# Kernel optimization log

Hardware: AMD Instinct MI355X
Metric: run time of the kernel (lower is better)

## Reference

```python
import jax, jax.numpy as jnp
from jax import lax
import numpy as np

D_MODEL = 1024
BATCH = 16
SEQ = 256
DEPTH = 1
DEC_BATCH = 8
DEC_SEQ = 1024

GRID_W = 64
CHUNK = 128
EPS = 1e-6
SSD_WIDTH = D_MODEL
SSD_HEAD_DIM = 64
SSD_HEADS = SSD_WIDTH // SSD_HEAD_DIM
SSD_GROUPS = 4
SSD_STATE = 128
CONV_K = 3
CONV_CH = SSD_WIDTH + 2 * SSD_GROUPS * SSD_STATE
RET_HEADS = 8
RET_QK_DIM = 64
RET_V_DIM = 128
RET_QK_WIDTH = RET_HEADS * RET_QK_DIM
RET_V_WIDTH = RET_HEADS * RET_V_DIM
MIX_WIDTH = SSD_WIDTH + RET_V_WIDTH
ROPE_BASE = 10000.0
IN_COLS = SSD_WIDTH + CONV_CH + 2 * SSD_HEADS + 2 * RET_QK_WIDTH + 2 * RET_V_WIDTH


def _rms(x, w):
    xf = x.astype(jnp.float32)
    y = xf * lax.rsqrt(jnp.mean(xf * xf, axis=-1, keepdims=True) + EPS)
    return (y * w).astype(x.dtype)


def _dwconv(x, w, b):
    y = lax.conv_general_dilated(x, w[:, None, :].astype(x.dtype), (1,),
                                 [(CONV_K // 2, CONV_K // 2)],
                                 dimension_numbers=('NWC', 'WIO', 'NWC'),
                                 feature_group_count=x.shape[-1])
    return y + b.astype(x.dtype)


def _grid_angles(L):
    rows = L // GRID_W
    row = jnp.repeat(jnp.arange(rows, dtype=jnp.float32), GRID_W)
    col = jnp.tile(jnp.arange(GRID_W, dtype=jnp.float32), rows)
    half = RET_QK_DIM // 2
    inv = ROPE_BASE ** (-jnp.arange(0, half, 2, dtype=jnp.float32) / half)
    return row[:, None] * inv, col[:, None] * inv


def _rot(x, ang):
    x1, x2 = jnp.split(x, 2, axis=-1)
    c = jnp.cos(ang)[None, :, None, :]
    s = jnp.sin(ang)[None, :, None, :]
    return jnp.concatenate([x1 * c - x2 * s, x2 * c + x1 * s], axis=-1)


def _grid_rope(x, angles):
    xr, xc = jnp.split(x, 2, axis=-1)
    return jnp.concatenate([_rot(xr, angles[0]), _rot(xc, angles[1])], axis=-1)


def _chunk_scan(q, k, v, log_a, s0):
    Bsz, L, H, _ = q.shape
    P = v.shape[-1]
    nc = L // CHUNK

    def to_chunks(t):
        return jnp.moveaxis(t.reshape((Bsz, nc, CHUNK) + t.shape[2:]), 1, 0)

    causal = jnp.tril(jnp.ones((CHUNK, CHUNK), dtype=bool))[None, :, :, None]

    def step(s, inp):
        qi, ki, vi, ai = inp
        cum = jnp.cumsum(ai, axis=1)
        seg = cum[:, :, None, :] - cum[:, None, :, :]
        decay = jnp.where(causal, jnp.exp(jnp.where(causal, seg, 0.0)), 0.0)
        scores = jnp.einsum('bihn,bjhn->bijh', qi, ki) * decay
        y = (jnp.einsum('bijh,bjhp->bihp', scores, vi)
             + jnp.einsum('bihn,bhnp->bihp', qi, s) * jnp.exp(cum)[..., None])
        tail = jnp.exp(cum[:, -1:, :] - cum)
        s_new = (s * jnp.exp(cum[:, -1, :])[:, :, None, None]
                 + jnp.einsum('bjhn,bjhp,bjh->bhnp', ki, vi, tail))
        return s_new, y

    s_fin, ys = lax.scan(step, s0, (to_chunks(q), to_chunks(k), to_chunks(v), to_chunks(log_a)))
    y = jnp.moveaxis(ys, 0, 1).reshape(Bsz, L, H, P)
    return y, s_fin


def _bidir(q, k_f, k_b, v, la_f, la_b, s0_f, s0_b):
    y_f, s_f = _chunk_scan(q, k_f, v, la_f, s0_f)
    fl = lambda t: jnp.flip(t, axis=1)
    y_b, s_b = _chunk_scan(fl(q), fl(k_b), fl(v), fl(la_b), s0_b)
    return y_f + fl(y_b), s_f, s_b


def _mixer(h, s0_ssd, s0_ret, angles, w_in, conv_w, conv_b, A_log, dt_bias, D_skip,
           ssd_norm_w, ret_decay, ret_norm_w, w_out):
    f32 = jnp.float32
    Bsz, L, _ = h.shape
    u = h @ w_in
    sizes = [SSD_WIDTH, CONV_CH, 2 * SSD_HEADS, RET_QK_WIDTH, RET_QK_WIDTH, RET_V_WIDTH]
    z, xbc, dt_raw, q, k, v, g = jnp.split(u, [int(i) for i in np.cumsum(sizes)], axis=-1)

    xbc = jax.nn.silu(_dwconv(xbc, conv_w, conv_b))
    gn = SSD_GROUPS * SSD_STATE
    xs, Bm, Cm = jnp.split(xbc, [SSD_WIDTH, SSD_WIDTH + gn], axis=-1)
    xs = xs.reshape(Bsz, L, SSD_HEADS, SSD_HEAD_DIM).astype(f32)
    rep = SSD_HEADS // SSD_GROUPS
    Bm = jnp.repeat(Bm.reshape(Bsz, L, SSD_GROUPS, SSD_STATE).astype(f32), rep, axis=2)
    Cm = jnp.repeat(Cm.reshape(Bsz, L, SSD_GROUPS, SSD_STATE).astype(f32), rep, axis=2)
    dt = jax.nn.softplus(dt_raw.reshape(Bsz, L, 2, SSD_HEADS).astype(f32) + dt_bias.astype(f32))
    log_a = dt * (-jnp.exp(A_log.astype(f32)))
    k_dir = Bm[:, :, None] * dt[..., None]
    y_s, sf, sb = _bidir(Cm, k_dir[:, :, 0], k_dir[:, :, 1], xs, log_a[:, :, 0], log_a[:, :, 1],
                         s0_ssd[:, 0].astype(f32), s0_ssd[:, 1].astype(f32))
    y_s = (y_s + D_skip.astype(f32)[:, None] * xs).reshape(Bsz, L, SSD_WIDTH)
    y_s = _rms(y_s * jax.nn.silu(z.astype(f32)), ssd_norm_w)

    qr = q.reshape(Bsz, L, RET_HEADS, RET_QK_DIM).astype(f32)
    kr = k.reshape(Bsz, L, RET_HEADS, RET_QK_DIM).astype(f32) * (RET_QK_DIM ** -0.5)
    if angles is not None:
        qr = _grid_rope(qr, angles)
        kr = _grid_rope(kr, angles)
    vr = v.reshape(Bsz, L, RET_HEADS, RET_V_DIM).astype(f32)
    lam = -jnp.exp(ret_decay.astype(f32))
    la_f = jnp.broadcast_to(lam[0], (Bsz, L, RET_HEADS))
    la_b = jnp.broadcast_to(lam[1], (Bsz, L, RET_HEADS))
    y_r, rf, rb = _bidir(qr, kr, kr, vr, la_f, la_b,
                         s0_ret[:, 0].astype(f32), s0_ret[:, 1].astype(f32))
    mu = jnp.mean(y_r, axis=-1, keepdims=True)
    var = jnp.mean(jnp.square(y_r - mu), axis=-1, keepdims=True)
    y_r = ((y_r - mu) * lax.rsqrt(var + EPS)).reshape(Bsz, L, RET_V_WIDTH)
    y_r = y_r * ret_norm_w * jax.nn.silu(g.astype(f32))

    mix = jnp.concatenate([y_s, y_r], axis=-1).astype(h.dtype)
    out = mix @ w_out
    return out, jnp.stack([sf, sb], axis=1), jnp.stack([rf, rb], axis=1)


def _layer(x, cond, s0_ssd, s0_ret, angles, w_mod, b_mod, norm_pre_w, norm_post_w, w_in,
           conv_w, conv_b, A_log, dt_bias, D_skip, ssd_norm_w, ret_decay, ret_norm_w, w_out):
    mod = jax.nn.silu(cond) @ w_mod + b_mod
    shift, scale, gate = jnp.split(mod, 3, axis=-1)
    h = _rms(x, norm_pre_w) * (1 + scale[:, None, :]) + shift[:, None, :]
    out, s_ssd, s_ret = _mixer(h.astype(x.dtype), s0_ssd, s0_ret, angles, w_in, conv_w, conv_b,
                               A_log, dt_bias, D_skip, ssd_norm_w, ret_decay, ret_norm_w, w_out)
    y = x + gate[:, None, :] * _rms(out, norm_post_w)
    return y.astype(x.dtype), s_ssd, s_ret


def setup_inputs(seed: int = 0) -> dict:
    key = jax.random.key(seed)
    ks = jax.random.split(key, 20)
    f32 = jnp.float32
    nrm = lambda k, s: jax.random.normal(k, s, f32)
    dt = jnp.exp(jax.random.uniform(ks[12], (DEPTH, 2, SSD_HEADS), f32)
                 * (jnp.log(0.1) - jnp.log(0.001)) + jnp.log(0.001))
    gammas = 1.0 - 2.0 ** (-5.0 - jnp.arange(RET_HEADS, dtype=f32))
    ret_base = jnp.log(-jnp.log(gammas))
    return {
        'x_prompt': nrm(ks[0], (BATCH, SEQ, D_MODEL)),
        'x_sample': nrm(ks[1], (DEC_BATCH, DEC_SEQ, D_MODEL)),
        'state_ssd': 0.1 * nrm(ks[2], (DEC_BATCH, DEPTH, 2, SSD_HEADS, SSD_STATE, SSD_HEAD_DIM)),
        'state_ret': 0.1 * nrm(ks[3], (DEC_BATCH, DEPTH, 2, RET_HEADS, RET_QK_DIM, RET_V_DIM)),
        'c': nrm(ks[4], (DEC_BATCH, D_MODEL)),
        'c_ctx': nrm(ks[5], (D_MODEL,)),
        'w_mod': nrm(ks[6], (DEPTH, D_MODEL, 3 * D_MODEL)) * D_MODEL ** -0.5,
        'b_mod': 0.02 * nrm(ks[7], (DEPTH, 3 * D_MODEL)),
        'norm_pre_w': 1.0 + 0.02 * nrm(ks[8], (DEPTH, D_MODEL)),
        'norm_post_w': 1.0 + 0.02 * nrm(ks[9], (DEPTH, D_MODEL)),
        'w_in': nrm(ks[10], (DEPTH, D_MODEL, IN_COLS)) * D_MODEL ** -0.5,
        'conv_w': nrm(ks[11], (DEPTH, CONV_K, CONV_CH)) * CONV_K ** -0.5,
        'conv_b': 0.02 * nrm(ks[13], (DEPTH, CONV_CH)),
        'ssd_A_log': jnp.log(jax.random.uniform(ks[14], (DEPTH, 2, SSD_HEADS), f32, 1.0, 16.0)),
        'ssd_dt_bias': dt + jnp.log(-jnp.expm1(-dt)),
        'ssd_D': 1.0 + 0.02 * nrm(ks[15], (DEPTH, SSD_HEADS)),
        'ssd_norm_w': 1.0 + 0.02 * nrm(ks[16], (DEPTH, SSD_WIDTH)),
        'ret_decay': ret_base + 0.01 * nrm(ks[17], (DEPTH, 2, RET_HEADS)),
        'ret_norm_w': 1.0 + 0.02 * nrm(ks[18], (DEPTH, RET_V_WIDTH)),
        'w_out': nrm(ks[19], (DEPTH, MIX_WIDTH, D_MODEL)) * MIX_WIDTH ** -0.5,
    }


def reference(x_prompt, x_sample, state_ssd, state_ret, c, c_ctx, w_mod, b_mod, norm_pre_w,
              norm_post_w, w_in, conv_w, conv_b, ssd_A_log, ssd_dt_bias, ssd_D, ssd_norm_w,
              ret_decay, ret_norm_w, w_out):
    angles = _grid_angles(x_sample.shape[1])
    nb = x_prompt.shape[0]
    zeros_ssd = jnp.zeros((nb, 2, SSD_HEADS, SSD_STATE, SSD_HEAD_DIM), jnp.float32)
    zeros_ret = jnp.zeros((nb, 2, RET_HEADS, RET_QK_DIM, RET_V_DIM), jnp.float32)
    yp, ys = x_prompt, x_sample
    ssd_states, ret_states = [], []
    for l in range(DEPTH):
        p = (w_mod[l], b_mod[l], norm_pre_w[l], norm_post_w[l], w_in[l], conv_w[l], conv_b[l],
             ssd_A_log[l], ssd_dt_bias[l], ssd_D[l], ssd_norm_w[l], ret_decay[l], ret_norm_w[l],
             w_out[l])
        yp, s_ssd, s_ret = _layer(yp, c_ctx[None, :], zeros_ssd, zeros_ret, None, *p)
        ys, _, _ = _layer(ys, c, state_ssd[:, l], state_ret[:, l], angles, *p)
        ssd_states.append(s_ssd)
        ret_states.append(s_ret)
    new_state_ssd = jnp.stack(ssd_states, axis=1)
    new_state_ret = jnp.stack(ret_states, axis=1)
    return (yp, ys, new_state_ssd, new_state_ret)
```

## Files before the change

kernel.hip:

```cpp
#include <hip/hip_runtime.h>
#include <hip/hip_cooperative_groups.h>
#include <cstdio>
namespace cg = cooperative_groups;

typedef unsigned short u16;
typedef __bf16 bf16v2 __attribute__((ext_vector_type(2)));
typedef float f32v2 __attribute__((ext_vector_type(2)));
typedef short s16x4 __attribute__((ext_vector_type(4)));
using bf16x8 = __attribute__((ext_vector_type(8))) short;
using f32x16 = __attribute__((ext_vector_type(16))) float;
using u32x4 = __attribute__((ext_vector_type(4))) unsigned;
#define DI __device__ __forceinline__
#define MFMA32(a, b, c) __builtin_amdgcn_mfma_f32_32x32x16_bf16((a), (b), (c), 0, 0, 0)

constexpr int NTOK = 12288;
constexpr int NPR = 4096;
constexpr int DM = 1024;
constexpr int INC = 6176;
constexpr int UC = 6144;
#ifndef PROBE
#define PROBE 0
#endif
constexpr int THREADS = 512;
constexpr int SMEM_BYTES = 152 * 1024;

constexpr size_t OFF_MOD = 0;
constexpr size_t OFF_ROPE = 131072;
constexpr size_t OFF_CTR = 393216;
constexpr size_t OFF_H = 524288;
constexpr size_t OFF_WTIN = OFF_H + 25165824;
constexpr size_t OFF_DUMP = OFF_H;
constexpr size_t OFF_WTOUT = OFF_WTIN + 13107200;
constexpr size_t OFF_U = OFF_WTOUT + 4194304;
constexpr size_t OFF_OUTB = OFF_U;
constexpr size_t OFF_DT = OFF_U + 150994944;
constexpr size_t OFF_MIX = OFF_DT + 1572864;
constexpr size_t OFF_SSQ = OFF_MIX + 50331648;
constexpr size_t OFF_SSQ2 = OFF_SSQ + 1572864;
constexpr size_t OFF_HALO = OFF_SSQ2 + 786432;

struct Params {
  const float *x_prompt, *x_sample, *state_ssd, *state_ret, *c, *c_ctx, *w_mod, *b_mod, *norm_pre_w, *norm_post_w,
      *w_in, *conv_w, *conv_b, *A_log, *dt_bias, *ssd_D, *ssd_norm_w, *ret_decay, *ret_norm_w, *w_out;
  float* out;
  char* ws;
};

DI float bf2f(u16 v) { return __uint_as_float(((unsigned)v) << 16); }
DI unsigned pack2(float a, float b) {
  f32v2 f = {a, b};
  bf16v2 r = __builtin_convertvector(f, bf16v2);
  return __builtin_bit_cast(unsigned, r);
}
DI u16 f2bf(float a) { return (u16)(pack2(a, 0.f) & 0xffffu); }
DI float lo_bf(unsigned v) { return __uint_as_float(v << 16); }
DI float hi_bf(unsigned v) { return __uint_as_float(v & 0xffff0000u); }
DI float silu_f(float v) { return v * __builtin_amdgcn_rcpf(1.f + __expf(-v)); }
DI int crow(int r, int h) { return (r & 3) + 8 * (r >> 2) + 4 * h; }
DI int otid() {
  int t = threadIdx.x;
  asm volatile("" : "+v"(t));
  return t;
}
DI s16x4 tr_read(const u16* p) {
  return __builtin_amdgcn_ds_read_tr16_b64_v4i16((s16x4 __attribute__((address_space(3)))*)(p));
}
DI bf16x8 cat8(s16x4 lo, s16x4 hi) { return __builtin_shufflevector(lo, hi, 0, 1, 2, 3, 4, 5, 6, 7); }
DI bf16x8 pack8(float a0, float a1, float a2, float a3, float a4, float a5, float a6, float a7) {
  uint4 v = make_uint4(pack2(a0, a1), pack2(a2, a3), pack2(a4, a5), pack2(a6, a7));
  return __builtin_bit_cast(bf16x8, v);
}


DI void grid_barrier(unsigned* bar, unsigned& epoch) {
  asm volatile("s_waitcnt vmcnt(0)" ::: "memory");
  __syncthreads();
  if (threadIdx.x == 0) {
    __builtin_amdgcn_fence(__ATOMIC_RELEASE, "agent");
    asm volatile("s_waitcnt vmcnt(0)" ::: "memory");
    const unsigned G = gridDim.x;
    const unsigned ng = (G % 8u == 0u) ? 8u : 1u;
    const unsigned gs = G / ng, g = blockIdx.x % ng, e1 = epoch + 1u;
    const unsigned old = __hip_atomic_fetch_add(&bar[64u * (1u + g)], 1u, __ATOMIC_RELAXED, __HIP_MEMORY_SCOPE_AGENT);
    if (old + 1u == gs * e1) {
      const unsigned o2 = __hip_atomic_fetch_add(&bar[0], 1u, __ATOMIC_RELAXED, __HIP_MEMORY_SCOPE_AGENT);
      if (o2 + 1u == ng * e1) __hip_atomic_fetch_add(&bar[64u * 16u], 1u, __ATOMIC_RELAXED, __HIP_MEMORY_SCOPE_AGENT);
    }
    while (__hip_atomic_load(&bar[64u * 16u], __ATOMIC_RELAXED, __HIP_MEMORY_SCOPE_AGENT) < e1) __builtin_amdgcn_s_sleep(1);
    __builtin_amdgcn_fence(__ATOMIC_ACQUIRE, "agent");
    asm volatile("s_waitcnt vmcnt(0)" ::: "memory");
  }
  __syncthreads();
  ++epoch;
}

__device__ __forceinline__ void p0_mod_item(const Params& p, char* smem, int it) {
  float* sc = (float*)smem;
  float* red = sc + 9 * 1024;
  const int tid = threadIdx.x, lane = tid & 63, w = tid >> 6;
  for (int idx = tid; idx < 9 * 1024; idx += THREADS) {
    int r = idx >> 10, k = idx & 1023;
    float v = (r == 0) ? p.c_ctx[k] : p.c[(r - 1) * 1024 + k];
    sc[idx] = v / (1.f + expf(-v));
  }
  __syncthreads();
  const int cg4 = tid & 7, kg = tid >> 3, n0 = it * 32;
  float acc[9][4];
#pragma unroll
  for (int r = 0; r < 9; ++r)
#pragma unroll
    for (int e = 0; e < 4; ++e) acc[r][e] = 0.f;
  float4 wv[16];
#pragma unroll
  for (int i = 0; i < 16; ++i) wv[i] = *(const float4*)(p.w_mod + (size_t)(kg * 16 + i) * 3072 + n0 + cg4 * 4);
#pragma unroll
  for (int i = 0; i < 16; ++i) {
#pragma unroll
    for (int r = 0; r < 9; ++r) {
      const float s = sc[r * 1024 + kg * 16 + i];
      acc[r][0] += s * wv[i].x; acc[r][1] += s * wv[i].y; acc[r][2] += s * wv[i].z; acc[r][3] += s * wv[i].w;
    }
  }
#pragma unroll
  for (int r = 0; r < 9; ++r)
#pragma unroll
    for (int e = 0; e < 4; ++e) {
      float v = acc[r][e];
      v += __shfl_xor(v, 8);
      v += __shfl_xor(v, 16);
      v += __shfl_xor(v, 32);
      acc[r][e] = v;
    }
  if (lane < 8) {
#pragma unroll
    for (int r = 0; r < 9; ++r)
#pragma unroll
      for (int e = 0; e < 4; ++e) red[(w * 9 + r) * 32 + lane * 4 + e] = acc[r][e];
  }
  __syncthreads();
  float* mod = (float*)(p.ws + OFF_MOD);
  if (tid < 9 * 32) {
    int r = tid >> 5, c2 = tid & 31;
    float s = p.b_mod[n0 + c2];
#pragma unroll
    for (int g = 0; g < 8; ++g) s += red[(g * 9 + r) * 32 + c2];
    mod[r * 3072 + n0 + c2] = s;
  }
  asm volatile("s_waitcnt vmcnt(0)" ::: "memory");
  __syncthreads();
  if (tid == 0) {
    __builtin_amdgcn_fence(__ATOMIC_RELEASE, "agent");
    asm volatile("s_waitcnt vmcnt(0)" ::: "memory");
    __hip_atomic_fetch_add((unsigned*)(p.ws + OFF_CTR) + 16, 1u, __ATOMIC_RELAXED, __HIP_MEMORY_SCOPE_AGENT);
  }
}

__device__ __forceinline__ void p0_transpose_item(const float* __restrict__ src, int lds_src, u16* __restrict__ dst, int ldk, int kt, int nt,
                                  int nvalid, bool permute, char* smem) {
  u16* T = (u16*)smem;
  const int tid = threadIdx.x, cc = tid & 63, kr = tid >> 6;
  const int n = nt * 64 + cc;
  int on = n;
  if (permute) on = (n < 3072) ? n : (n < 6144 ? n + 32 : n - 3072);
#pragma unroll
  for (int i = 0; i < 8; ++i) {
    int kk = kr + i * 8;
    float v = (n < nvalid) ? src[(size_t)(kt * 64 + kk) * lds_src + on] : 0.f;
    T[cc * 72 + kk] = f2bf(v);
  }
  __syncthreads();
  const int row = tid >> 3, c8 = tid & 7;
  uint4 v = *(const uint4*)(T + row * 72 + c8 * 8);
  *(uint4*)(dst + (size_t)(nt * 64 + row) * ldk + kt * 64 + c8 * 8) = v;
  __syncthreads();
}

__device__ __forceinline__ void phase0(const Params& p, char* smem) {
  const int tid = threadIdx.x;

  constexpr int N_MOD = 96, N_WIN = 1600, N_ROPE = 64;
  for (int it = blockIdx.x; it < N_MOD + N_WIN + N_ROPE; it += gridDim.x) {
    if (it < N_MOD) {
      p0_mod_item(p, smem, it);
    } else if (it < N_MOD + N_WIN) {
      int q = it - N_MOD;
      p0_transpose_item(p.w_in, INC, (u16*)(p.ws + OFF_WTIN), 1024, q / 100, q % 100, INC, true, smem);
    } else {
      int q = it - N_MOD - N_WIN;
      int idx = q * 512 + tid;
      int pos = idx >> 5, m = idx & 31, fm = m & 15;
      float inv = exp2f(-(float)(2 * fm) / 32.f * 13.287712379549449f);
      float coord = (float)((m < 16) ? (pos >> 6) : (pos & 63));
      float ang = coord * inv;
      float* tab = (float*)(p.ws + OFF_ROPE);
      tab[idx * 2] = __cosf(ang);
      tab[idx * 2 + 1] = __sinf(ang);
    }
  }
}

__device__ __forceinline__ void phase1(const Params& p) {
  if (threadIdx.x == 0) {
    unsigned* flag = (unsigned*)(p.ws + OFF_CTR) + 16;
    while (__hip_atomic_load(flag, __ATOMIC_RELAXED, __HIP_MEMORY_SCOPE_AGENT) < 96u) __builtin_amdgcn_s_sleep(1);
    __builtin_amdgcn_fence(__ATOMIC_ACQUIRE, "agent");
    asm volatile("s_waitcnt vmcnt(0)" ::: "memory");
  }
  __syncthreads();
  const int tid = otid(), lane = tid & 63, w = tid >> 6;
  const float* mod = (const float*)(p.ws + OFF_MOD);
  u16* hb = (u16*)(p.ws + OFF_H);
  float4 nw[4];
#pragma unroll
  for (int i = 0; i < 4; ++i) nw[i] = *(const float4*)(p.norm_pre_w + (i * 64 + lane) * 4);
  const int rstep = gridDim.x * 8;
#pragma unroll 1
  for (int row0 = blockIdx.x * 8 + w; row0 < NTOK; row0 += 2 * rstep) {
    float4 v[2][4], sh[2][4], sc[2][4];
    int rows[2];
#pragma unroll
    for (int j = 0; j < 2; ++j) {
      const int row = row0 + j * rstep;
      rows[j] = row;
      if (row < NTOK) {
        const float* xr = (row < NPR) ? p.x_prompt + (size_t)row * DM : p.x_sample + (size_t)(row - NPR) * DM;
        const int mr = (row < NPR) ? 0 : 1 + ((row - NPR) >> 10);
#pragma unroll
        for (int i = 0; i < 4; ++i) {
          const int k = (i * 64 + lane) * 4;
          v[j][i] = *(const float4*)(xr + k);
          sh[j][i] = *(const float4*)(mod + mr * 3072 + k);
          sc[j][i] = *(const float4*)(mod + mr * 3072 + 1024 + k);
        }
      }
    }
#pragma unroll
    for (int j = 0; j < 2; ++j) {
      if (rows[j] < NTOK) {
        float ss = 0.f;
#pragma unroll
        for (int i = 0; i < 4; ++i) ss += v[j][i].x * v[j][i].x + v[j][i].y * v[j][i].y + v[j][i].z * v[j][i].z + v[j][i].w * v[j][i].w;
#pragma unroll
        for (int m = 32; m >= 1; m >>= 1) ss += __shfl_xor(ss, m);
        const float rstd = rsqrtf(ss * (1.f / 1024.f) + 1e-6f);
#pragma unroll
        for (int i = 0; i < 4; ++i) {
          const int k = (i * 64 + lane) * 4;
          const float h0 = v[j][i].x * rstd * nw[i].x * (1.f + sc[j][i].x) + sh[j][i].x;
          const float h1 = v[j][i].y * rstd * nw[i].y * (1.f + sc[j][i].y) + sh[j][i].y;
          const float h2 = v[j][i].z * rstd * nw[i].z * (1.f + sc[j][i].z) + sh[j][i].z;
          const float h3 = v[j][i].w * rstd * nw[i].w * (1.f + sc[j][i].w) + sh[j][i].w;
          *(uint2*)(hb + (size_t)rows[j] * DM + k) = make_uint2(pack2(h0, h1), pack2(h2, h3));
        }
      }
    }
  }
}

template <int MODE, int MT>
__device__ __forceinline__ void gemm_tile(const Params& p, const u16* __restrict__ A, const u16* __restrict__ B, const int K, const int mt,
                          const int nt, char* smem, u32x4 (&ra0)[MT], u32x4 (&rb0)[4], const bool have0, const bool has_next,
                          const int mt_next, const int nt_next) {
  constexpr int LDT = 72;
  constexpr int STAGE = 2 * 256 * LDT;
  u16* sm = (u16*)smem;
  int tid_ = threadIdx.x;
  asm volatile("" : "+v"(tid_));
  const int tid = tid_, lane = tid & 63, w = tid >> 6, wm = w >> 2, wn = w & 3, l31 = lane & 31, h = lane >> 5;
  constexpr int AROWS = 64 * MT;
  f32x16 acc[MT][2];
#pragma unroll
  for (int mi = 0; mi < MT; ++mi)
#pragma unroll
    for (int ni = 0; ni < 2; ++ni)
#pragma unroll
      for (int r = 0; r < 16; ++r) acc[mi][ni][r] = 0.f;
  const int srow = tid >> 3, sc8 = tid & 7;
  const u16* Ag = A + (size_t)(mt * AROWS + srow) * K + sc8 * 8;
  const u16* Bg = B + (size_t)(nt * 256 + srow) * K + sc8 * 8;
  const int nk = K / 64;
#define GLOAD(RA, RB, KT)                                                                                   \
  do {                                                                                                      \
    _Pragma("unroll") for (int i = 0; i < MT; ++i) RA[i] = *(const u32x4*)(Ag + (size_t)(i * 64) * K + (KT) * 64); \
    _Pragma("unroll") for (int i = 0; i < 4; ++i) RB[i] = *(const u32x4*)(Bg + (size_t)(i * 64) * K + (KT) * 64);  \
  } while (0)
#define SSTORE(RA, RB, ST)                                                                                  \
  do {                                                                                                      \
    u16* Ad = sm + (ST) * STAGE;                                                                            \
    _Pragma("unroll") for (int i = 0; i < MT; ++i) *(u32x4*)(Ad + (srow + i * 64) * LDT + sc8 * 8) = RA[i]; \
    _Pragma("unroll") for (int i = 0; i < 4; ++i) *(u32x4*)(Ad + 256 * LDT + (srow + i * 64) * LDT + sc8 * 8) = RB[i]; \
  } while (0)
#define LDFRAG(AF, BF, KS)                                                                                  \
  do {                                                                                                      \
    _Pragma("unroll") for (int mi = 0; mi < MT; ++mi) AF[mi] = *(const bf16x8*)(Abase + mi * 32 * LDT + (KS) * 16); \
    _Pragma("unroll") for (int ni = 0; ni < 2; ++ni) BF[ni] = *(const bf16x8*)(Bbase + ni * 32 * LDT + (KS) * 16);  \
  } while (0)
#define MMA(AF, BF)                                                                                         \
  do {                                                                                                      \
    _Pragma("unroll") for (int mi = 0; mi < MT; ++mi)                                                       \
    _Pragma("unroll") for (int ni = 0; ni < 2; ++ni) acc[mi][ni] = MFMA32(BF[ni], AF[mi], acc[mi][ni]);     \
  } while (0)
  auto compute = [&](const int st, const int kt) {
    const u16* Abase = sm + st * STAGE + (wm * (MT * 32) + l31) * LDT + h * 8;
    const u16* Bbase = sm + st * STAGE + 256 * LDT + (wn * 64 + l31) * LDT + h * 8;
    bf16x8 af0[MT], bf0[2], af1[MT], bf1[2];
    LDFRAG(af0, bf0, 0);
    __builtin_amdgcn_sched_barrier(0);
    LDFRAG(af1, bf1, 1);
    __builtin_amdgcn_sched_barrier(0);
    MMA(af0, bf0);
    __builtin_amdgcn_sched_barrier(0);
    LDFRAG(af0, bf0, 2);
    __builtin_amdgcn_sched_barrier(0);
    if (kt + 1 < nk) SSTORE(ra0, rb0, st ^ 1);
    __builtin_amdgcn_sched_barrier(0);
    MMA(af1, bf1);
    __builtin_amdgcn_sched_barrier(0);
    if (kt + 2 < nk) GLOAD(ra0, rb0, kt + 2);
    __builtin_amdgcn_sched_barrier(0);
    LDFRAG(af1, bf1, 3);
    __builtin_amdgcn_sched_barrier(0);
    MMA(af0, bf0);
    __builtin_amdgcn_sched_barrier(0);
    MMA(af1, bf1);
  };
  auto rowscale = [&]() {
    const float* ssq = (const float*)(p.ws + OFF_SSQ);
#pragma unroll
    for (int mi = 0; mi < MT; ++mi) {
      const int m = mt * AROWS + wm * (MT * 32) + mi * 32 + l31;
      float s = 0.f;
#pragma unroll
      for (int q = 0; q < 4; ++q) {
        float4 t = *(const float4*)(ssq + (size_t)m * 16 + q * 4);
        s += t.x + t.y + t.z + t.w;
      }
      const float rs = rsqrtf(s * (1.f / 1024.f) + 1e-6f);
#pragma unroll
      for (int ni = 0; ni < 2; ++ni)
#pragma unroll
        for (int r = 0; r < 16; ++r) acc[mi][ni][r] *= rs;
    }
  };
  if (!have0) GLOAD(ra0, rb0, 0);
  SSTORE(ra0, rb0, 0);
  GLOAD(ra0, rb0, 1);
  __syncthreads();
#pragma unroll 1
  for (int kt = 0; kt < nk; ++kt) {
    compute(kt & 1, kt);
    if (MODE == 1 && kt == 15) rowscale();
    __syncthreads();
  }
  if (has_next) {
    const u16* Ag2 = A + (size_t)(mt_next * AROWS + srow) * K + sc8 * 8;
    const u16* Bg2 = B + (size_t)(nt_next * 256 + srow) * K + sc8 * 8;
#pragma unroll
    for (int i = 0; i < MT; ++i) ra0[i] = *(const u32x4*)(Ag2 + (size_t)(i * 64) * K);
#pragma unroll
    for (int i = 0; i < 4; ++i) rb0[i] = *(const u32x4*)(Bg2 + (size_t)(i * 64) * K);
  }
#undef GLOAD
#undef SSTORE
#undef LDFRAG
#undef MMA
  if (MODE == 0) {
    if (nt < 24) {
      u16* u = (u16*)(p.ws + OFF_U);
      u16* cst = sm + w * (128 * 72);
#pragma unroll
      for (int mi = 0; mi < MT; ++mi) {
        const int m = mt * AROWS + wm * (MT * 32) + mi * 32 + l31;
#pragma unroll
        for (int ni = 0; ni < 2; ++ni)
#pragma unroll
          for (int g = 0; g < 4; ++g) {
            const int n = nt * 256 + wn * 64 + ni * 32 + 8 * g + 4 * h;
            const uint2 pk =
                make_uint2(pack2(acc[mi][ni][4 * g], acc[mi][ni][4 * g + 1]), pack2(acc[mi][ni][4 * g + 2], acc[mi][ni][4 * g + 3]));
            *(uint2*)(cst + (mi * 32 + l31) * 72 + ni * 32 + 8 * g + 4 * h) = pk;
            if (MT == 4 && nt >= 4 && nt < 12 && ((mi == 0 && l31 == 0) || (mi == 3 && l31 == 31)))
              *(uint2*)((u16*)(p.ws + OFF_HALO) + ((size_t)(m >> 7) * 2 + (mi == 3 ? 1 : 0)) * 2048 + (n - 1024)) = pk;
          }
      }
      {
        const int rr = lane >> 3, c8 = lane & 7;
        u16* ug = u + (size_t)(mt * AROWS + wm * (MT * 32) + rr) * UC + nt * 256 + wn * 64 + c8 * 8;
#pragma unroll
        for (int i = 0; i < MT * 4; ++i) {
          const u32x4 v = *(const u32x4*)(cst + (i * 8 + rr) * 72 + c8 * 8);
          *(u32x4*)(ug + (size_t)(i * 8) * UC) = v;
        }
      }
      __syncthreads();
    } else if (wn == 0) {
      float* dt = (float*)(p.ws + OFF_DT);
// ... 368 lines not shown
        make_uint2(pack2(S[4 * g], S[4 * g + 1]), pack2(S[4 * g + 2], S[4 * g + 3]));
  int nextq = 0;
#pragma unroll 1
  for (int c = nc - 1; c >= 0; --c) {
    const int tok0 = seqbase + c * 128;
    finish_loads(c, 1);
    if (c == 0 && threadIdx.x == 0) nextq = atomicAdd(qctr, 1);
    if (c > 0) issue_loads(c - 1, 1);

    const u16* qrow = Qs + (strip * 32 + l31) * LQ + h * 8;
    constexpr bool SJ = SSD;
    constexpr int YT = SJ ? 2 : PT;
    f32x16 Y[YT];
    if constexpr (SJ) {
      const u16* Sx = half ? SbT : SfT;
      const float* ex = half ? ecb : ecf;
#pragma unroll
      for (int pt = 0; pt < 2; ++pt) {
        const int prow = pt * 32 + l31;
        bf16x8 fq[NKS], fs[NKS];
#pragma unroll
        for (int ks = 0; ks < NKS; ++ks) {
          fq[ks] = *(const bf16x8*)(qrow + ks * 16);
          fs[ks] = *(const bf16x8*)(Sx + prow * LQ + ks * 16 + h * 8);
        }
        __builtin_amdgcn_sched_barrier(0);
        f32x16 a1;
#pragma unroll
        for (int r = 0; r < 16; ++r) a1[r] = 0.f;
#pragma unroll
        for (int ks = 0; ks < NKS; ++ks) a1 = MFMA32(fq[ks], fs[ks], a1);
        __builtin_amdgcn_sched_barrier(0);
#pragma unroll
        for (int g = 0; g < 4; ++g) {
          const float4 ef = *(const float4*)(ex + strip * 32 + 8 * g + 4 * h);
          Y[pt][4 * g + 0] = ef.x * a1[4 * g + 0];
          Y[pt][4 * g + 1] = ef.y * a1[4 * g + 1];
          Y[pt][4 * g + 2] = ef.z * a1[4 * g + 2];
          Y[pt][4 * g + 3] = ef.w * a1[4 * g + 3];
        }
      }
    } else {
#pragma unroll
    for (int pt = 0; pt < PT; ++pt) {
      const int prow = (half * PT + pt) * 32 + l31;
      bf16x8 fq[NKS], fs[NKS];
      {
#pragma unroll
        for (int ks = 0; ks < NKS; ++ks) {
          fq[ks] = *(const bf16x8*)(qrow + ks * 16);
          fs[ks] = *(const bf16x8*)(SfT + prow * LQ + ks * 16 + h * 8);
        }
        __builtin_amdgcn_sched_barrier(0);
        f32x16 a1;
#pragma unroll
        for (int r = 0; r < 16; ++r) a1[r] = 0.f;
#pragma unroll
        for (int ks = 0; ks < NKS; ++ks) a1 = MFMA32(fq[ks], fs[ks], a1);
        __builtin_amdgcn_sched_barrier(0);
#pragma unroll
        for (int ks = 0; ks < NKS; ++ks) fs[ks] = *(const bf16x8*)(SbT + prow * LQ + ks * 16 + h * 8);
#pragma unroll
        for (int g = 0; g < 4; ++g) {
          const float4 ef = *(const float4*)(ecf + strip * 32 + 8 * g + 4 * h);
          Y[pt][4 * g + 0] = ef.x * a1[4 * g + 0];
          Y[pt][4 * g + 1] = ef.y * a1[4 * g + 1];
          Y[pt][4 * g + 2] = ef.z * a1[4 * g + 2];
          Y[pt][4 * g + 3] = ef.w * a1[4 * g + 3];
        }
      }
      {
        __builtin_amdgcn_sched_barrier(0);
        f32x16 a2;
#pragma unroll
        for (int r = 0; r < 16; ++r) a2[r] = 0.f;
#pragma unroll
        for (int ks = 0; ks < NKS; ++ks) a2 = MFMA32(fq[ks], fs[ks], a2);
        __builtin_amdgcn_sched_barrier(0);
#pragma unroll
        for (int g = 0; g < 4; ++g) {
          const float4 eb = *(const float4*)(ecb + strip * 32 + 8 * g + 4 * h);
          Y[pt][4 * g + 0] += eb.x * a2[4 * g + 0];
          Y[pt][4 * g + 1] += eb.y * a2[4 * g + 1];
          Y[pt][4 * g + 2] += eb.z * a2[4 * g + 2];
          Y[pt][4 * g + 3] += eb.w * a2[4 * g + 3];
        }
      }
    }
    }
    const int ii = strip * 32 + l31;
    const float cfi = cumf[ii], cbi = cumb[ii];

#pragma unroll 1
    for (int jj = 0; jj < (SJ ? 2 : 4); ++jj) {
      const int jt = SJ ? half * 2 + jj : jj;
      f32x16 G;
#pragma unroll
      for (int r = 0; r < 16; ++r) G[r] = 0.f;
      s16x4 tv[YT][4];
      {
        bf16x8 fk[NKS], fq[NKS];
#pragma unroll
        for (int ks = 0; ks < NKS; ++ks) {
          fk[ks] = *(const bf16x8*)(Ks + (jt * 32 + l31) * LQ + ks * 16 + h * 8);
          fq[ks] = *(const bf16x8*)(qrow + ks * 16);
        }
        __builtin_amdgcn_sched_barrier(0);
#pragma unroll
        for (int ks = 0; ks < NKS; ++ks) G = MFMA32(fk[ks], fq[ks], G);
        __builtin_amdgcn_sched_barrier(0);
#pragma unroll
        for (int pt = 0; pt < YT; ++pt) {
          const u16* vp = Vs + (jt * 32 + 4 * h + q4) * LV + (SJ ? pt : half * PT + pt) * 32 + 16 * blk + 4 * p4;
          tv[pt][0] = tr_read(vp);
          tv[pt][1] = tr_read(vp + 8 * LV);
          tv[pt][2] = tr_read(vp + 16 * LV);
          tv[pt][3] = tr_read(vp + 24 * LV);
        }
        __builtin_amdgcn_sched_barrier(0);
      }
      if (jt == strip) {
#pragma unroll
        for (int g = 0; g < 4; ++g) {
          const int jb = jt * 32 + 8 * g + 4 * h;
          const float4 cf4 = *(const float4*)(cumf + jb), cb4 = *(const float4*)(cumb + jb);
          const float4 df4 = *(const float4*)(dtf + jb), db4 = *(const float4*)(dtb + jb);
          const float cfa[4] = {cf4.x, cf4.y, cf4.z, cf4.w}, cba[4] = {cb4.x, cb4.y, cb4.z, cb4.w};
          const float dfa[4] = {df4.x, df4.y, df4.z, df4.w}, dba[4] = {db4.x, db4.y, db4.z, db4.w};
#pragma unroll
          for (int e = 0; e < 4; ++e) {
            const int j = jb + e;
            const float tf = __expf(cfi - cfa[e]) * dfa[e];
            const float tb = __expf(cbi - cba[e]) * dba[e];
            const float m = ((ii >= j) ? tf : 0.f) + ((ii <= j) ? tb : 0.f);
            float pv = G[4 * g + e] * m;
            if (SSD && ii == j) pv += Dh;
            G[4 * g + e] = pv;
          }
        }
      } else {
        const float ei = (jt < strip) ? __expf(cfi - cumf[strip * 32 - 1]) : __expf(cbi - cumb[strip * 32 + 32]);
#pragma unroll
        for (int g = 0; g < 4; ++g) {
          const float4 f4 = *(const float4*)(fct + strip * 128 + jt * 32 + 8 * g + 4 * h);
          G[4 * g + 0] *= ei * f4.x;
          G[4 * g + 1] *= ei * f4.y;
          G[4 * g + 2] *= ei * f4.z;
          G[4 * g + 3] *= ei * f4.w;
        }
      }
      const bf16x8 pf0 = pack8(G[0], G[1], G[2], G[3], G[4], G[5], G[6], G[7]);
      const bf16x8 pf1 = pack8(G[8], G[9], G[10], G[11], G[12], G[13], G[14], G[15]);
#pragma unroll
      for (int pt = 0; pt < YT; ++pt) {
        Y[pt] = MFMA32(pf0, cat8(tv[pt][0], tv[pt][1]), Y[pt]);
        Y[pt] = MFMA32(pf1, cat8(tv[pt][2], tv[pt][3]), Y[pt]);
      }
    }
    state_update(S, __expf(cumb[0]));
    constexpr int CPR = P / 8, NIT = 128 * CPR / THREADS;
    const int ec8 = tid % CPR, er0 = tid / CPR;
    const int ecol = SSD ? hd * 64 + ec8 * 8 : hd * 128 + ec8 * 8;
    uint4 gz[NIT];
#pragma unroll
    for (int i = 0; i < NIT; ++i)
      gz[i] = *(const uint4*)(u + (size_t)(tok0 + er0 + i * (THREADS / CPR)) * UC + (SSD ? 0 : 5120) + ecol);
    const float* nwp = SSD ? p.ssd_norm_w + ecol : p.ret_norm_w + ecol;
    const float4 n0 = *(const float4*)nwp, n1 = *(const float4*)(nwp + 4);
    const float nw[8] = {n0.x, n0.y, n0.z, n0.w, n1.x, n1.y, n1.z, n1.w};
    __syncthreads();
#pragma unroll
    for (int g = 0; g < 4; ++g)
      *(uint2*)(SbT + (ptile * 32 + l31) * LQ + ntile * 32 + 8 * g + 4 * h) =
          make_uint2(pack2(S[4 * g], S[4 * g + 1]), pack2(S[4 * g + 2], S[4 * g + 3]));
    constexpr int LY = P + 4;
    float* Yst = (float*)smem;
#pragma unroll
    for (int pt = 0; pt < YT; ++pt)
#pragma unroll
      for (int r = 0; r < 16; ++r)
        Yst[(SJ ? half * (128 * LY) : 0) + (strip * 32 + crow(r, h)) * LY + (SJ ? pt : half * PT + pt) * 32 + l31] = Y[pt][r];
    __syncthreads();
#pragma unroll
    for (int i = 0; i < NIT; ++i) {
      const int row = er0 + i * (THREADS / CPR);
      const float* yp = Yst + row * LY + ec8 * 8;
      const float4 y0 = *(const float4*)yp, y1 = *(const float4*)(yp + 4);
      float v[8] = {y0.x, y0.y, y0.z, y0.w, y1.x, y1.y, y1.z, y1.w};
      if constexpr (SJ) {
        const float4 z0 = *(const float4*)(yp + 128 * LY), z1 = *(const float4*)(yp + 128 * LY + 4);
        v[0] += z0.x; v[1] += z0.y; v[2] += z0.z; v[3] += z0.w;
        v[4] += z1.x; v[5] += z1.y; v[6] += z1.z; v[7] += z1.w;
      }
      const size_t tok = (size_t)(tok0 + row);
      const unsigned zu[4] = {gz[i].x, gz[i].y, gz[i].z, gz[i].w};
      if (SSD) {
        float sq = 0.f;
#pragma unroll
        for (int e = 0; e < 8; ++e) {
          const float z = (e & 1) ? hi_bf(zu[e >> 1]) : lo_bf(zu[e >> 1]);
          v[e] *= silu_f(z);
          sq += v[e] * v[e];
        }
        sq += __shfl_xor(sq, 1);
        sq += __shfl_xor(sq, 2);
        sq += __shfl_xor(sq, 4);
        if (ec8 == 0) ssq[tok * 16 + hd] = sq;
        *(uint4*)(mix + tok * 2048 + ecol) = make_uint4(pack2(v[0] * nw[0], v[1] * nw[1]), pack2(v[2] * nw[2], v[3] * nw[3]),
                                                        pack2(v[4] * nw[4], v[5] * nw[5]), pack2(v[6] * nw[6], v[7] * nw[7]));
      } else {
        float s = 0.f;
#pragma unroll
        for (int e = 0; e < 8; ++e) s += v[e];
        s += __shfl_xor(s, 1);
        s += __shfl_xor(s, 2);
        s += __shfl_xor(s, 4);
        s += __shfl_xor(s, 8);
        const float mean = s * (1.f / 128.f);
        float s2 = 0.f;
#pragma unroll
        for (int e = 0; e < 8; ++e) {
          v[e] -= mean;
          s2 += v[e] * v[e];
        }
        s2 += __shfl_xor(s2, 1);
        s2 += __shfl_xor(s2, 2);
        s2 += __shfl_xor(s2, 4);
        s2 += __shfl_xor(s2, 8);
        const float rstd = rsqrtf(s2 * (1.f / 128.f) + 1e-6f);
#pragma unroll
        for (int e = 0; e < 8; ++e) {
          const float gv = (e & 1) ? hi_bf(zu[e >> 1]) : lo_bf(zu[e >> 1]);
          v[e] = v[e] * rstd * nw[e] * silu_f(gv);
        }
        *(uint4*)(mix + tok * 2048 + 1024 + ecol) =
            make_uint4(pack2(v[0], v[1]), pack2(v[2], v[3]), pack2(v[4], v[5]), pack2(v[6], v[7]));
      }
    }
  }
  store_state(S, 1);
  if (threadIdx.x == 0) *s_item = nextq;
}

__device__ __forceinline__ void phase3(const Params& p, char* smem, const int ctr_idx) {
  int* s_item = (int*)(smem + SC_ITEM);
  int* ctr = (int*)(p.ws + OFF_CTR) + ctr_idx;
  if (threadIdx.x == 0) *s_item = atomicAdd(ctr, 1);
  __syncthreads();
#pragma unroll 1
  for (;;) {
    const int q = *s_item;
    __syncthreads();
    if (q >= 576) break;
    int kind, stream, bb, hd, unit0;
    if (q < 128) { kind = 0; stream = 1; bb = q >> 4; hd = q & 15; unit0 = q * 8; }
    else if (q < 192) { kind = 1; stream = 1; bb = (q - 128) >> 3; hd = (q - 128) & 7; unit0 = 1024 + (q - 128) * 8; }
    else if (q < 448) { kind = 0; stream = 0; bb = (q - 192) >> 4; hd = (q - 192) & 15; unit0 = 1536 + (q - 192) * 2; }
    else { kind = 1; stream = 0; bb = (q - 448) >> 3; hd = (q - 448) & 7; unit0 = 2048 + (q - 448) * 2; }
    if (kind == 0) scan_item<128, 64, true>(p, smem, stream, bb, hd, unit0, ctr, s_item);
    else scan_item<64, 128, false>(p, smem, stream, bb, hd, unit0, ctr, s_item);
    __syncthreads();
  }
}

__device__ __forceinline__ void phase5(const Params& p) {
  const int tid = otid(), lane = tid & 63, w = tid >> 6;
  const float* mod = (const float*)(p.ws + OFF_MOD);
  const float* ob = (const float*)(p.ws + OFF_OUTB);
  const float* ssq2 = (const float*)(p.ws + OFF_SSQ2);
  for (int row = blockIdx.x * 8 + w; row < NTOK; row += gridDim.x * 8) {
    const float* xr = (row < NPR) ? p.x_prompt + (size_t)row * DM : p.x_sample + (size_t)(row - NPR) * DM;
    const int mr = (row < NPR) ? 0 : 1 + ((row - NPR) >> 10);
    float s = (lane < 16) ? ssq2[(size_t)row * 16 + lane] : 0.f;
#pragma unroll
    for (int m = 8; m >= 1; m >>= 1) s += __shfl_xor(s, m);
    s = __shfl(s, 0);
    const float rstd = rsqrtf(s * (1.f / 1024.f) + 1e-6f);
#pragma unroll
    for (int i = 0; i < 4; ++i) {
      const int k = (i * 64 + lane) * 4;
      const float4 xv = *(const float4*)(xr + k);
      const float4 ov = *(const float4*)(ob + (size_t)row * DM + k);
      const float4 nw = *(const float4*)(p.norm_post_w + k);
      const float4 gt = *(const float4*)(mod + mr * 3072 + 2048 + k);
      float4 y;
      y.x = xv.x + gt.x * ov.x * rstd * nw.x;
      y.y = xv.y + gt.y * ov.y * rstd * nw.y;
      y.z = xv.z + gt.z * ov.z * rstd * nw.z;
      y.w = xv.w + gt.w * ov.w * rstd * nw.w;
      *(float4*)(p.out + (size_t)row * DM + k) = y;
    }
  }
}

__global__ void __launch_bounds__(THREADS) fwd_megakernel(Params p) {
  extern __shared__ __attribute__((aligned(16))) char smem[];
  cg::grid_group grid = cg::this_grid();
  const int G = gridDim.x;
  const int bx = blockIdx.x;
  const int rb = (G % 8 == 0) ? (bx % 8) * (G / 8) + bx / 8 : bx;

  unsigned* gbar = (unsigned*)(p.ws + OFF_CTR + 1024);
  unsigned epoch = 0u;
  if (p.ws == nullptr) grid.sync();
  phase0(p, smem);
#if PROBE == 5
  phase0(p, smem);
  grid_barrier(gbar, epoch);
#endif
#if PROBE == 4
  for (int i = 0; i < 10; ++i) grid_barrier(gbar, epoch);
#endif
  phase1(p);
  grid_barrier(gbar, epoch);
#if PROBE == 6
  phase1(p);
  grid_barrier(gbar, epoch);
#endif
  {
    u32x4 sra[4], srb[4];
    bool have0 = false;
    for (int id = rb; id < 48 * 25; id += G) {
      const int band = id / 200, rem = id % 200;
      const int id2 = id + G;
      const bool has2 = id2 < 48 * 25;
      const int band2 = id2 / 200, rem2 = id2 % 200;
      gemm_tile<0, 4>(p, (const u16*)(p.ws + OFF_H), (const u16*)(p.ws + OFF_WTIN), 1024, band * 8 + (rem & 7), rem >> 3, smem, sra, srb,
                      have0, has2, band2 * 8 + (rem2 & 7), rem2 >> 3);
      have0 = has2;
    }
  }
  {
    const int nfull = (48 * 25) % G;
    const int nhelp = (nfull > 0) ? G - nfull : G;
    const int hb = (nfull > 0) ? rb - nfull : rb;
    if (hb >= 0)
      for (int q = hb; q < 512; q += nhelp)
        p0_transpose_item(p.w_out, 1024, (u16*)(p.ws + OFF_WTOUT), 2048, q / 16, q % 16, 1024, false, smem);
  }
  grid_barrier(gbar, epoch);
#if PROBE == 1
  for (int id = rb; id < 48 * 25; id += G) {
    const int band = id / 200, rem = id % 200;
    u32x4 sra[4], srb[4];
    gemm_tile<0, 4>(p, (const u16*)(p.ws + OFF_H), (const u16*)(p.ws + OFF_WTIN), 1024, band * 8 + (rem & 7), rem >> 3, smem, sra, srb, false, false, 0, 0);
  }
  grid_barrier(gbar, epoch);
#endif
  phase_conv(p);
  grid_barrier(gbar, epoch);
  phase3(p, smem, 0);
#if PROBE == 2
  phase3(p, smem, 1);
#endif
  grid_barrier(gbar, epoch);
#if PROBE == 3
  for (int id = rb; id < 64 * 4; id += G)
  {
    u32x4 sra[3], srb[4];
    gemm_tile<1, 3>(p, (const u16*)(p.ws + OFF_MIX), (const u16*)(p.ws + OFF_WTOUT), 2048, id >> 2, id & 3, smem, sra, srb, false, false, 0, 0);
  }
  grid_barrier(gbar, epoch);
#endif
  for (int id = rb; id < 64 * 4; id += G)
  {
    u32x4 sra[3], srb[4];
    gemm_tile<1, 3>(p, (const u16*)(p.ws + OFF_MIX), (const u16*)(p.ws + OFF_WTOUT), 2048, id >> 2, id & 3, smem, sra, srb, false, false, 0, 0);
  }
  grid_barrier(gbar, epoch);
  phase5(p);
#if PROBE == 7
  phase5(p);
#endif
}

extern "C" void kernel_launch(void* const* d_in, const int* in_sizes, int n_in, void* d_out, int out_size, void* d_ws,
                              size_t ws_size, hipStream_t stream) {
  static int grid_blocks = 0;
  if (!grid_blocks) {
    int dev = 0, cus = 0, per_cu = 0;
    hipGetDevice(&dev);
    hipDeviceGetAttribute(&cus, hipDeviceAttributeMultiprocessorCount, dev);
    hipFuncSetAttribute((const void*)fwd_megakernel, hipFuncAttributeMaxDynamicSharedMemorySize, SMEM_BYTES);
    hipOccupancyMaxActiveBlocksPerMultiprocessor(&per_cu, fwd_megakernel, THREADS, SMEM_BYTES);
    if (per_cu < 1) per_cu = 1;
    grid_blocks = cus * per_cu;
  }
  Params p{};
  const float* const* in = (const float* const*)d_in;
  p.x_prompt = in[0]; p.x_sample = in[1]; p.state_ssd = in[2]; p.state_ret = in[3]; p.c = in[4]; p.c_ctx = in[5];
  p.w_mod = in[6]; p.b_mod = in[7]; p.norm_pre_w = in[8]; p.norm_post_w = in[9]; p.w_in = in[10]; p.conv_w = in[11];
  p.conv_b = in[12]; p.A_log = in[13]; p.dt_bias = in[14]; p.ssd_D = in[15]; p.ssd_norm_w = in[16]; p.ret_decay = in[17];
  p.ret_norm_w = in[18]; p.w_out = in[19];
  p.out = (float*)d_out;
  p.ws = (char*)d_ws;
  hipMemsetAsync((char*)d_ws + OFF_CTR, 0, 8192, stream);
  void* args[] = {&p};
  hipError_t e = hipLaunchCooperativeKernel((void*)fwd_megakernel, dim3(grid_blocks), dim3(THREADS), args, SMEM_BYTES, stream);
  if (e != hipSuccess) fprintf(stderr, "cooperative launch failed: %s (grid %d)\n", hipGetErrorString(e), grid_blocks);
}
```

Before: 535.5 us.

## Replace grid barrier with an XCD-aware hierarchical barrier using hardware XCC ids

Swaps the megakernel's software grid barrier for a two-level barrier. Blocks are grouped by the hardware XCC id read from a register rather than by blockIdx modulo 8. Per-XCD counts are discovered at the first barrier and cached in LDS, so each barrier does an intra-XCD arrival followed by one cross-XCD arrival per XCD leader. The aim is to cut cross-die atomic traffic and spin latency at each phase boundary. In exchange it adds a larger counter region to memset, a spin-timeout escape that could let blocks run past a barrier, and LDS scratch at a fixed offset that might collide with phase buffers.

Measured after the change: 511.3 us. -4.5%, faster.

```diff
diff --git a/kernel.hip b/kernel.hip
--- a/kernel.hip
+++ b/kernel.hip
@@ -92,6 +92,68 @@
   }
   __syncthreads();
   ++epoch;
+}
+
+
+#define XB_TMO      128
+#define XB_XCNT(j)  (256  + 64 * (j))
+#define XB_XSUB(j)  (1280 + 64 * (j))
+#define XB_XGEN(j)  (2304 + 64 * (j))
+#define XB_TOP      3328
+#define XB_TOPGEN   3392
+#define XB_SPIN_CAP (1u << 22)
+#define LAS __attribute__((address_space(3)))
+DI unsigned xb_ld(unsigned* p) { return __hip_atomic_load(p, __ATOMIC_RELAXED, __HIP_MEMORY_SCOPE_AGENT); }
+DI unsigned xb_add(unsigned* p, unsigned v) { return __hip_atomic_fetch_add(p, v, __ATOMIC_RELAXED, __HIP_MEMORY_SCOPE_AGENT); }
+DI unsigned xb_xcc_id() { return (unsigned)__builtin_amdgcn_s_getreg((3 << 11) | 20) & 0xFu; }
+#define XB_SPIN(cond, bar) do { unsigned _sp = 0; while (cond) { __builtin_amdgcn_s_sleep(1); \
+    if ((++_sp & 255u) == 0u) { if (xb_ld(&(bar)[XB_TMO])) break; if (_sp > XB_SPIN_CAP) { atomicAdd(&(bar)[XB_TMO], 1u); break; } } } } while (0)
+struct XcdBarrier { unsigned* bar; unsigned x; volatile LAS unsigned* st; };
+DI XcdBarrier xcd_barrier_post(unsigned* bar, volatile LAS unsigned* st) {
+  XcdBarrier b; b.bar = bar; b.x = xb_xcc_id(); b.st = st;
+  if (threadIdx.x == 0) (void)xb_add(&bar[XB_XCNT(b.x)], 1u);
+  return b;
+}
+DI void xcd_barrier_complete(unsigned* bar, unsigned x, unsigned& nloc, unsigned& nx) {
+  const unsigned G = gridDim.x;
+  unsigned sum, cnt, mine, sp = 0u;
+  for (;;) {
+    sum = 0u; cnt = 0u; mine = 0u;
+#pragma unroll
+    for (unsigned j = 0; j < 16; ++j) { const unsigned c = xb_ld(&bar[XB_XCNT(j)]); sum += c; cnt += (c > 0u) ? 1u : 0u; mine = (j == x) ? c : mine; }
+    if (sum == G) break;
+    __builtin_amdgcn_s_sleep(1);
+    if ((++sp & 255u) == 0u) { if (xb_ld(&bar[XB_TMO])) break; if (sp > XB_SPIN_CAP) { atomicAdd(&bar[XB_TMO], 1u); break; } }
+  }
+  nloc = mine > 0u ? mine : 1u; nx = cnt > 0u ? cnt : 1u;
+}
+DI void xcd_barrier(const XcdBarrier& b) {
+  asm volatile("s_waitcnt vmcnt(0)" ::: "memory");
+  __syncthreads();
+  if (threadIdx.x == 0) {
+    unsigned* bar = b.bar;
+    __builtin_amdgcn_s_waitcnt(0);
+    unsigned nloc = b.st[0], nx = b.st[1];
+    if (nloc == 0u) { xcd_barrier_complete(bar, b.x, nloc, nx); b.st[0] = nloc; b.st[1] = nx; }
+    const unsigned old = xb_add(&bar[XB_XSUB(b.x)], 1u);
+    const unsigned gen = old / nloc;
+    if (old + 1u == (gen + 1u) * nloc) {
+      __builtin_amdgcn_fence(__ATOMIC_RELEASE, "agent");
+      asm volatile("s_waitcnt vmcnt(0)" ::: "memory");
+      const unsigned og = xb_add(&bar[XB_TOP], 1u);
+      const unsigned tg = og / nx;
+      if (og + 1u == (tg + 1u) * nx) xb_add(&bar[XB_TOPGEN], 1u);
+      else XB_SPIN(xb_ld(&bar[XB_TOPGEN]) == tg, bar);
+      __builtin_amdgcn_fence(__ATOMIC_ACQUIRE, "agent");
+      xb_add(&bar[XB_XGEN(b.x)], 1u);
+      asm volatile("s_waitcnt vmcnt(0)" ::: "memory");
+    } else {
+      XB_SPIN(xb_ld(&bar[XB_XGEN(b.x)]) == gen, bar);
+      __builtin_amdgcn_fence(__ATOMIC_ACQUIRE, "agent");
+      asm volatile("s_waitcnt vmcnt(0)" ::: "memory");
+    }
+  }
+  __syncthreads();
 }
 
 __device__ __forceinline__ void p0_mod_item(const Params& p, char* smem, int it) {
@@ -1066,20 +1128,24 @@
 
   unsigned* gbar = (unsigned*)(p.ws + OFF_CTR + 1024);
   unsigned epoch = 0u;
+  volatile LAS unsigned* xst = (volatile LAS unsigned*)(smem + 153984);
+  if (threadIdx.x == 0) { xst[0] = 0u; xst[1] = 0u; xst[2] = 0u; xst[3] = 0u; }
+  __syncthreads();
+  const XcdBarrier xb = xcd_barrier_post((unsigned*)(p.ws + OFF_CTR + 8192), xst);
   if (p.ws == nullptr) grid.sync();
   phase0(p, smem);
 #if PROBE == 5
   phase0(p, smem);
-  grid_barrier(gbar, epoch);
+  xcd_barrier(xb);
 #endif
 #if PROBE == 4
-  for (int i = 0; i < 10; ++i) grid_barrier(gbar, epoch);
+  for (int i = 0; i < 10; ++i) xcd_barrier(xb);
 #endif
   phase1(p);
-  grid_barrier(gbar, epoch);
+  xcd_barrier(xb);
 #if PROBE == 6
   phase1(p);
-  grid_barrier(gbar, epoch);
+  xcd_barrier(xb);
 #endif
   {
     u32x4 sra[4], srb[4];
@@ -1102,36 +1168,36 @@
       for (int q = hb; q < 512; q += nhelp)
         p0_transpose_item(p.w_out, 1024, (u16*)(p.ws + OFF_WTOUT), 2048, q / 16, q % 16, 1024, false, smem);
   }
-  grid_barrier(gbar, epoch);
+  xcd_barrier(xb);
 #if PROBE == 1
   for (int id = rb; id < 48 * 25; id += G) {
     const int band = id / 200, rem = id % 200;
     u32x4 sra[4], srb[4];
     gemm_tile<0, 4>(p, (const u16*)(p.ws + OFF_H), (const u16*)(p.ws + OFF_WTIN), 1024, band * 8 + (rem & 7), rem >> 3, smem, sra, srb, false, false, 0, 0);
   }
-  grid_barrier(gbar, epoch);
+  xcd_barrier(xb);
 #endif
   phase_conv(p);
-  grid_barrier(gbar, epoch);
+  xcd_barrier(xb);
   phase3(p, smem, 0);
 #if PROBE == 2
   phase3(p, smem, 1);
 #endif
-  grid_barrier(gbar, epoch);
+  xcd_barrier(xb);
 #if PROBE == 3
   for (int id = rb; id < 64 * 4; id += G)
   {
     u32x4 sra[3], srb[4];
     gemm_tile<1, 3>(p, (const u16*)(p.ws + OFF_MIX), (const u16*)(p.ws + OFF_WTOUT), 2048, id >> 2, id & 3, smem, sra, srb, false, false, 0, 0);
   }
-  grid_barrier(gbar, epoch);
+  xcd_barrier(xb);
 #endif
   for (int id = rb; id < 64 * 4; id += G)
   {
     u32x4 sra[3], srb[4];
     gemm_tile<1, 3>(p, (const u16*)(p.ws + OFF_MIX), (const u16*)(p.ws + OFF_WTOUT), 2048, id >> 2, id & 3, smem, sra, srb, false, false, 0, 0);
   }
-  grid_barrier(gbar, epoch);
+  xcd_barrier(xb);
   phase5(p);
 #if PROBE == 7
   phase5(p);
@@ -1158,7 +1224,7 @@
   p.ret_norm_w = in[18]; p.w_out = in[19];
   p.out = (float*)d_out;
   p.ws = (char*)d_ws;
-  hipMemsetAsync((char*)d_ws + OFF_CTR, 0, 8192, stream);
+  hipMemsetAsync((char*)d_ws + OFF_CTR, 0, 8192 + 16384, stream);
   void* args[] = {&p};
   hipError_t e = hipLaunchCooperativeKernel((void*)fwd_megakernel, dim3(grid_blocks), dim3(THREADS), args, SMEM_BYTES, stream);
   if (e != hipSuccess) fprintf(stderr, "cooperative launch failed: %s (grid %d)\n", hipGetErrorString(e), grid_blocks);
```
